# Kernel optimization log

Measured on AMD Instinct MI355X. Metric: run time of the kernel, lower is better.

## Reference

```python
import math
import numpy as np
import jax
import jax.numpy as jnp
from jax import lax

D_MODEL = 1024
BATCH = 16
SEQ = 2048
DEPTH = 4

CTX_LEN = 256
GRID_W = 64
N_GROUPS = 4
GROUP_W = D_MODEL // N_GROUPS
N_HEADS_GROUP = 4
HEAD_DIM = GROUP_W // N_HEADS_GROUP
GQA_KV_HEADS = 2
DIFF_QK_DIM = HEAD_DIM // 2
RWKV_DECAY_LORA = 32
RWKV_A_LORA = 32
RWKV_GATE_LORA = 64
D_FF = -(-8 * D_MODEL // (3 * 256)) * 256
BLOCK_Q = 128
RET_CHUNK = 128
ROPE_THETA = 10000.0
LN_EPS = 1e-5
QK_NORM_EPS = 1e-6
RWKV_GN_EPS = 64e-5
ADA_INIT = 0.5
DEEPNORM_ALPHA = (2 * DEPTH) ** 0.25
DEEPNORM_BETA = (8 * DEPTH) ** -0.25

RWKV_SPLITS = (GROUP_W, GROUP_W, GROUP_W, 2 * RWKV_DECAY_LORA, 2 * RWKV_A_LORA, RWKV_GATE_LORA)
GQA_SPLITS = (GROUP_W, GQA_KV_HEADS * HEAD_DIM, GQA_KV_HEADS * HEAD_DIM)
DIFF_SPLITS = (GROUP_W, GROUP_W, GROUP_W)
RET_SPLITS = (GROUP_W, GROUP_W, GROUP_W, GROUP_W)
IN_SPLITS = (sum(RWKV_SPLITS), sum(GQA_SPLITS), sum(DIFF_SPLITS), sum(RET_SPLITS))
IN_W = sum(IN_SPLITS)


def _split(t, sizes):
    idx = np.cumsum(sizes)[:-1].tolist()
    return jnp.split(t, idx, axis=-1)


def layer_norm(x, g, b, eps=LN_EPS):
    xf = x.astype(jnp.float32)
    mu = jnp.mean(xf, -1, keepdims=True)
    var = jnp.mean(jnp.square(xf - mu), -1, keepdims=True)
    return ((xf - mu) * lax.rsqrt(var + eps) * g + b).astype(x.dtype)


def head_norm(x, eps):
    xf = x.astype(jnp.float32)
    mu = jnp.mean(xf, -1, keepdims=True)
    var = jnp.mean(jnp.square(xf - mu), -1, keepdims=True)
    return (xf - mu) * lax.rsqrt(var + eps)


def rms_norm(x, g, eps=QK_NORM_EPS):
    xf = x.astype(jnp.float32)
    return (xf * lax.rsqrt(jnp.mean(jnp.square(xf), -1, keepdims=True) + eps) * g).astype(x.dtype)


def modulate(h, shift, scale):
    return h * (1.0 + scale) + shift


def grid_positions(T):
    rows = T // GRID_W
    row = jnp.repeat(jnp.arange(rows, dtype=jnp.int32), GRID_W)
    col = jnp.tile(jnp.arange(GRID_W, dtype=jnp.int32), rows)
    return row, col


def rope_1d(x, pos):
    n = x.shape[-1]
    half = n // 2
    inv = ROPE_THETA ** (-jnp.arange(half, dtype=jnp.float32) * 2.0 / n)
    ang = pos.astype(jnp.float32)[:, None] * inv[None, :]
    shape = (pos.shape[0],) + (1,) * (x.ndim - 3) + (half,)
    cos = jnp.cos(ang).reshape(shape)
    sin = jnp.sin(ang).reshape(shape)
    x1, x2 = x[..., :half], x[..., half:]
    return jnp.concatenate([x1 * cos - x2 * sin, x1 * sin + x2 * cos], -1).astype(x.dtype)


def rope_axial(x, row, col):
    h = x.shape[-1] // 2
    return jnp.concatenate([rope_1d(x[..., :h], row), rope_1d(x[..., h:], col)], -1)


def query_blocks(fn, q):
    B, T = q.shape[:2]
    nb = T // BLOCK_Q
    qb = jnp.moveaxis(q.reshape((B, nb, BLOCK_Q) + q.shape[2:]), 1, 0)
    ob = lax.map(fn, qb)
    return jnp.moveaxis(ob, 0, 1).reshape((B, T) + ob.shape[3:])


def centred_shift(p, mu):
    zero = jnp.zeros_like(p[:, :1])
    nb = 0.5 * (jnp.concatenate([zero, p[:, :-1]], 1) + jnp.concatenate([p[:, 1:], zero], 1))
    return p + mu * (nb - p)


def rwkv7_scan(r, w, k, v, a, b, s0):
    xs = tuple(jnp.moveaxis(t.astype(jnp.float32), 2, 0) for t in (r, w, k, v, a, b))

    def step(s, inp):
        r_t, w_t, k_t, v_t, a_t, b_t = inp
        sa = jnp.einsum('dbhvk,dbhk->dbhv', s, a_t)
        s = s * w_t[..., None, :] + sa[..., :, None] * b_t[..., None, :] + v_t[..., :, None] * k_t[..., None, :]
        y = jnp.einsum('dbhvk,dbhk->dbhv', s, r_t)
        return s, y

    s_fin, ys = lax.scan(step, s0, xs)
    return jnp.moveaxis(ys, 0, 2), s_fin


def rwkv_mixer(p, prm, s0):
    w0, w_up, a0, a_up, g_up, k_k, k_a, r_k, ln_g, ln_b = prm
    B, T, _ = p.shape
    H, N = N_HEADS_GROUP, HEAD_DIM
    pr, pk, pv, pw, pa, pg = _split(p, RWKV_SPLITS)
    w = w0 + jnp.einsum('btdr,drc->btdc', jnp.tanh(pw.reshape(B, T, 2, RWKV_DECAY_LORA)), w_up)
    decay = jnp.exp(-jnp.exp((-jax.nn.softplus(-w) - 0.5).astype(jnp.float32)))
    a = jax.nn.sigmoid(a0 + jnp.einsum('btdr,drc->btdc', pa.reshape(B, T, 2, RWKV_A_LORA), a_up))
    g = jax.nn.sigmoid(pg) @ g_up
    kk = (pk * k_k).reshape(B, T, H, N).astype(jnp.float32)
    kk = kk / jnp.maximum(jnp.linalg.norm(kk, axis=-1, keepdims=True), 1e-12)
    k_dir = pk[:, :, None, :] * (1.0 + (a - 1.0) * k_a)
    both = lambda t: jnp.stack([t, jnp.flip(t, 1)])
    per_dir = lambda t: jnp.stack([t[:, :, 0], jnp.flip(t[:, :, 1], 1)]).reshape(2, B, T, H, N)
    r_d = both(pr.reshape(B, T, H, N))
    v_d = both(pv.reshape(B, T, H, N))
    kk_d = both(kk)
    w_d, k_d, a_d = per_dir(decay), per_dir(k_dir), per_dir(a)
    y_d, s_fin = rwkv7_scan(r_d, w_d, k_d, v_d, -kk_d, kk_d * a_d, s0)
    bonus = jnp.sum(r_d * k_d * r_k, -1, keepdims=True) * v_d
    y = y_d[0] + jnp.flip(y_d[1], 1)
    bonus = bonus[0] + jnp.flip(bonus[1], 1)
    out = head_norm(y, RWKV_GN_EPS).reshape(B, T, GROUP_W) * ln_g + ln_b
    out = (out + bonus.reshape(B, T, GROUP_W)) * g
    return out, s_fin


def retention_dir(q, k, v, gamma, s0):
    B, T, H, dk = q.shape
    C = RET_CHUNK
    nc = T // C
    lg = jnp.log(gamma)
    qc = q.reshape(B, nc, C, H, dk).astype(jnp.float32)
    kc = k.reshape(B, nc, C, H, dk).astype(jnp.float32)
    vc = v.reshape(B, nc, C, H, -1).astype(jnp.float32)
    i = jnp.arange(C, dtype=jnp.float32)
    dif = i[:, None] - i[None, :]
    dmat = jnp.where(dif >= 0, jnp.exp(jnp.maximum(dif, 0.0)[None] * lg[:, None, None]), 0.0)
    intra = jnp.einsum('bnhij,bnjhe->bnihe', jnp.einsum('bnihd,bnjhd->bnhij', qc, kc) * dmat, vc)
    k_dec = kc * jnp.exp((C - 1.0 - i)[:, None] * lg[None, :])[:, :, None]
    kv = jnp.einsum('bnjhd,bnjhe->nbhde', k_dec, vc)
    g_chunk = jnp.exp(C * lg)[None, :, None, None]

    def step(R, kv_n):
        return g_chunk * R + kv_n, R

    s_fin, Rs = lax.scan(step, s0, kv)
    q_dec = qc * jnp.exp((i + 1.0)[:, None] * lg[None, :])[:, :, None]
    inter = jnp.einsum('bnihd,nbhde->bnihe', q_dec, Rs)
    return (intra + inter).reshape(B, T, H, -1), s_fin


def retention_mixer(p, pos, s0):
    B, T, _ = p.shape
    H, N = N_HEADS_GROUP, HEAD_DIM
    pq, pk, pv, pg = _split(p, RET_SPLITS)
    q = pq.reshape(B, T, H, N)
    k = pk.reshape(B, T, H, N)
    v = pv.reshape(B, T, H, N)
    if pos is not None:
        q = rope_1d(q, pos)
        k = rope_1d(k, pos)
    k = k * N ** -0.5
    gam_f = 1.0 - 2.0 ** (-5.0 - jnp.arange(H, dtype=jnp.float32))
    gam_b = gam_f[::-1]
    o_f, s_f = retention_dir(q, k, v, gam_f, s0[0])
    o_b, s_b = retention_dir(jnp.flip(q, 1), jnp.flip(k, 1), jnp.flip(v, 1), gam_b, s0[1])
    o = head_norm(o_f + jnp.flip(o_b, 1), LN_EPS).reshape(B, T, GROUP_W)
    return jax.nn.silu(pg) * o, (s_f, s_b)


def gqa_heads(pq, pk, pv, qn, kn, row, col):
    B, T, _ = pq.shape
    q = rms_norm(pq.reshape(B, T, N_HEADS_GROUP, HEAD_DIM), qn)
    k = rms_norm(pk.reshape(B, T, GQA_KV_HEADS, HEAD_DIM), kn)
    v = pv.reshape(B, T, GQA_KV_HEADS, HEAD_DIM)
    if row is not None:
        q = rope_axial(q, row, col)
        k = rope_axial(k, row, col)
    return q, k, v


def gqa_attend(q, k, v):
    B, Tq, H, d = q.shape
    hkv = k.shape[2]
    qg = q.reshape(B, Tq, hkv, H // hkv, d)
    s = jnp.einsum('bqhgd,bkhd->bhgqk', qg, k) * d ** -0.5
    p = jax.nn.softmax(s.astype(jnp.float32), axis=-1).astype(v.dtype)
    return jnp.einsum('bhgqk,bkhd->bqhgd', p, v).reshape(B, Tq, H, d)


def diff_heads(pq, pk, pv, row, col):
    B, T, _ = pq.shape
    q = pq.reshape(B, T, N_HEADS_GROUP, 2, DIFF_QK_DIM)
    k = pk.reshape(B, T, N_HEADS_GROUP, 2, DIFF_QK_DIM)
    v = pv.reshape(B, T, N_HEADS_GROUP, HEAD_DIM)
    if row is not None:
        q = rope_axial(q, row, col)
        k = rope_axial(k, row, col)
    return q, k, v


def diff_attend(q, k, v, lam):
    s = jnp.einsum('bqhmd,bkhmd->bhmqk', q, k) * DIFF_QK_DIM ** -0.5
    p = jax.nn.softmax(s.astype(jnp.float32), axis=-1)
    a = p[:, :, 0] - lam * p[:, :, 1]
    return jnp.einsum('bhqk,bkhe->bqhe', a.astype(v.dtype), v)


def swiglu(h, w1, w2):
    u, gt = jnp.split(h @ w1, 2, axis=-1)
    return (jax.nn.silu(u) * gt) @ w2


def setup_inputs(seed: int = 0) -> dict:
    key = jax.random.key(seed)
    ks = jax.random.split(key, 40)
    f32 = jnp.float32
    L, D, C = DEPTH, D_MODEL, GROUP_W
    nrm = lambda k, shape, s: s * jax.random.normal(k, shape, f32)
    near_one = lambda k, shape: 1.0 + 0.05 * jax.random.normal(k, shape, f32)
    return {
        'x': nrm(ks[0], (BATCH, SEQ, D), 1.0),
        'c': nrm(ks[1], (BATCH, D), 1.0),
        'ctx': nrm(ks[2], (BATCH, CTX_LEN, D), 1.0),
        'c_ctx': nrm(ks[3], (D,), 1.0),
        'ada_w': nrm(ks[4], (L, D, 6 * D), ADA_INIT * D ** -0.5),
        'ada_b': nrm(ks[5], (L, 6 * D), 0.02),
        'w_in': nrm(ks[6], (L, D, IN_W), D ** -0.5),
        'rwkv_mu': jax.random.uniform(ks[7], (L, IN_SPLITS[0]), f32),
        'rwkv_w0': jax.random.uniform(ks[8], (L, 2, C), f32, -6.5, -1.5),
        'rwkv_w_up': nrm(ks[9], (L, 2, RWKV_DECAY_LORA, C), 0.5 * RWKV_DECAY_LORA ** -0.5),
        'rwkv_a0': nrm(ks[10], (L, 2, C), 0.1),
        'rwkv_a_up': nrm(ks[11], (L, 2, RWKV_A_LORA, C), 0.5 * RWKV_A_LORA ** -0.5),
# ... rest of the reference not shown
```

## Files before the change

### kernel.hip

```cpp
#include <hip/hip_runtime.h>
#include <hip/hip_cooperative_groups.h>
#include <cstdio>
#ifndef PROBE
#define PROBE 0
#endif
#ifndef SCAN_PM
#define SCAN_PM 0
#endif
namespace cg = cooperative_groups;

typedef unsigned short u16;
using bf16x8 = __attribute__((ext_vector_type(8))) short;
using f32x16 = __attribute__((ext_vector_type(16))) float;
using u32x4 = __attribute__((ext_vector_type(4))) unsigned;
#define DI __device__ __forceinline__
#define MFMA32(a, b, c) __builtin_amdgcn_mfma_f32_32x32x16_bf16((a), (b), (c), 0, 0, 0)

static constexpr int D = 1024, NBATCH = 16, SEQ = 2048, CTX = 256, TALL = 2304, MALL = 36864, NL = 4;
static constexpr int INW = 3264, INWP = 3328, DFF = 2816;
static constexpr float ALPHA = 1.681792830507429f;
static constexpr float LOG2E = 1.4426950408889634f;
static constexpr int SMEM_BYTES = 79872;
static constexpr int NWCONV = 3200;

struct Params {
  const float *x, *c, *ctx, *c_ctx, *ada_w, *ada_b, *w_in, *rwkv_mu, *rwkv_w0, *rwkv_w_up, *rwkv_a0, *rwkv_a_up,
      *rwkv_g_up, *rwkv_k_k, *rwkv_k_a, *rwkv_r_k, *rwkv_ln_g, *rwkv_ln_b, *gqa_q_norm, *gqa_k_norm, *diff_lambda,
      *diff_norm, *w_out, *post1_g, *post1_b, *ffn_w_in, *ffn_w_out, *post2_g, *post2_b;
  float* out;
  unsigned* counters;
  unsigned* bar;
  unsigned* cucnt;
  float *lamv, *mod, *ropeA, *ropeD, *ropeR, *cbuf;
  u16 *w_in_t, *w_out_t, *ffn_in_t, *ffn_out_t;
  float* zctx;
  u16 *pbuf, *abuf;
  u16* yd;
  u16* vt;
  float* stats;
};

DI u16 f2bf(float x) { unsigned u = __float_as_uint(x); u += 0x7fffu + ((u >> 16) & 1u); return (u16)(u >> 16); }
DI float bf2f(u16 v) { return __uint_as_float(((unsigned)v) << 16); }
typedef __bf16 bf16v2 __attribute__((ext_vector_type(2)));
typedef float f32v2 __attribute__((ext_vector_type(2)));
DI unsigned pack2(float a, float b) { f32v2 v = {a, b}; bf16v2 r = __builtin_convertvector(v, bf16v2); return __builtin_bit_cast(unsigned, r); }
DI int opaque_tid() { int t = threadIdx.x; asm volatile("" : "+v"(t)); return t; }
DI int crow(int i, int h) { return (i & 3) + 8 * (i >> 2) + 4 * h; }
DI float dpp_f(float x, const int ctrl_sel) {
  int v = __float_as_int(x), r;
  if (ctrl_sel == 0) r = __builtin_amdgcn_update_dpp(0, v, 0xB1, 0xF, 0xF, true);
  else if (ctrl_sel == 1) r = __builtin_amdgcn_update_dpp(0, v, 0x4E, 0xF, 0xF, true);
  else r = __builtin_amdgcn_update_dpp(0, v, 0x141, 0xF, 0xF, true);
  return __int_as_float(r);
}
DI float xhalf_max(float x) {
  const auto r_ = __builtin_amdgcn_permlane32_swap(__float_as_uint(x), __float_as_uint(x), false, false);
  return fmaxf(__uint_as_float(r_[0]), __uint_as_float(r_[1]));
}
DI float xhalf_sum(float x) {
  const auto r_ = __builtin_amdgcn_permlane32_swap(__float_as_uint(x), __float_as_uint(x), false, false);
  return __uint_as_float(r_[0]) + __uint_as_float(r_[1]);
}
DI float reduce8(float x) { x += dpp_f(x, 0); x += dpp_f(x, 1); x += dpp_f(x, 2); return x; }
DI float wave_sum(float x) {
  x += dpp_f(x, 0); x += dpp_f(x, 1); x += dpp_f(x, 2);
  x += __int_as_float(__builtin_amdgcn_update_dpp(0, __float_as_int(x), 0x140, 0xF, 0xF, true));
  const int xi = __float_as_int(x);
  const float a = __int_as_float(__builtin_amdgcn_readlane(xi, 0)), b = __int_as_float(__builtin_amdgcn_readlane(xi, 16));
  const float c = __int_as_float(__builtin_amdgcn_readlane(xi, 32)), d = __int_as_float(__builtin_amdgcn_readlane(xi, 48));
  return (a + b) + (c + d);
}
DI float* xrow_ptr(const Params& P, int m) {
  int b = m / TALL, t = m - b * TALL;
  return t < CTX ? P.zctx + ((size_t)(b * CTX + t)) * D : P.out + ((size_t)(b * SEQ + t - CTX)) * D;
}


#define XB_TMO      128
#define XB_XCNT(j)  (256  + 64 * (j))
#define XB_XSUB(j)  (1280 + 64 * (j))
#define XB_XGEN(j)  (2304 + 64 * (j))
#define XB_TOP      3328
#define XB_TOPGEN   3392
#define XCD_BAR_WORDS 3456
#define XB_SPIN_CAP (1u << 20)
#define LAS __attribute__((address_space(3)))
DI unsigned xb_ld(unsigned* p) { return __hip_atomic_load(p, __ATOMIC_RELAXED, __HIP_MEMORY_SCOPE_AGENT); }
DI unsigned xb_add(unsigned* p, unsigned v) { return __hip_atomic_fetch_add(p, v, __ATOMIC_RELAXED, __HIP_MEMORY_SCOPE_AGENT); }
DI unsigned xb_xcc_id() { return (unsigned)__builtin_amdgcn_s_getreg((3 << 11) | 20) & 0xFu; }
#define XB_SPIN(cond, bar) do { unsigned _sp = 0; while (cond) { __builtin_amdgcn_s_sleep(1); \
    if ((++_sp & 255u) == 0u) { if (xb_ld(&(bar)[XB_TMO])) break; if (_sp > XB_SPIN_CAP) { atomicAdd(&(bar)[XB_TMO], 1u); break; } } } } while (0)
struct XcdBarrier { unsigned* bar; unsigned x; volatile LAS unsigned* st; };
DI XcdBarrier xcd_barrier_post(unsigned* bar, volatile LAS unsigned* st) {
  XcdBarrier b; b.bar = bar; b.x = xb_xcc_id(); b.st = st;
  if (threadIdx.x == 0) (void)xb_add(&bar[XB_XCNT(b.x)], 1u);
  return b;
}
DI void xcd_barrier_complete(unsigned* bar, unsigned x, unsigned& nloc, unsigned& nx) {
  const unsigned G = gridDim.x * gridDim.y * gridDim.z;
  unsigned sum, cnt, mine, sp = 0u;
  for (;;) {
    sum = 0u; cnt = 0u; mine = 0u;
#pragma unroll
    for (unsigned j = 0; j < 16; ++j) { const unsigned c = xb_ld(&bar[XB_XCNT(j)]); sum += c; cnt += (c > 0u) ? 1u : 0u; mine = (j == x) ? c : mine; }
    if (sum == G) break;
    __builtin_amdgcn_s_sleep(1);
    if ((++sp & 255u) == 0u) { if (xb_ld(&bar[XB_TMO])) break; if (sp > XB_SPIN_CAP) { atomicAdd(&bar[XB_TMO], 1u); break; } }
  }
  nloc = mine > 0u ? mine : 1u; nx = cnt > 0u ? cnt : 1u;
}
DI void xcd_barrier(const XcdBarrier& b) {
  asm volatile("s_waitcnt vmcnt(0)" ::: "memory");
  __syncthreads();
  if (threadIdx.x == 0) {
    unsigned* bar = b.bar;
    __builtin_amdgcn_s_waitcnt(0);
    unsigned nloc = b.st[0], nx = b.st[1];
    if (nloc == 0u) { xcd_barrier_complete(bar, b.x, nloc, nx); b.st[0] = nloc; b.st[1] = nx; }
    const unsigned old = xb_add(&bar[XB_XSUB(b.x)], 1u);
    const unsigned gen = old / nloc;
    if (old + 1u == (gen + 1u) * nloc) {
      __builtin_amdgcn_fence(__ATOMIC_RELEASE, "agent");
      asm volatile("s_waitcnt vmcnt(0)" ::: "memory");
      const unsigned og = xb_add(&bar[XB_TOP], 1u);
      const unsigned tg = og / nx;
      if (og + 1u == (tg + 1u) * nx) xb_add(&bar[XB_TOPGEN], 1u);
      else XB_SPIN(xb_ld(&bar[XB_TOPGEN]) == tg, bar);
      __builtin_amdgcn_fence(__ATOMIC_ACQUIRE, "agent");
      xb_add(&bar[XB_XGEN(b.x)], 1u);
      asm volatile("s_waitcnt vmcnt(0)" ::: "memory");
    } else {
      XB_SPIN(xb_ld(&bar[XB_XGEN(b.x)]) == gen, bar);
      __builtin_amdgcn_fence(__ATOMIC_ACQUIRE, "agent");
      asm volatile("s_waitcnt vmcnt(0)" ::: "memory");
    }
  }
  __syncthreads();
}

__device__ void wconv_tile(const Params& P, int l, int tile, unsigned char* smem) {
  float* T = (float*)smem;
  const int tid = opaque_tid();
  const float* src; u16* dst; int ldN, ldK, k0, n0; int kind;
  if (tile < 832) { kind = 0; int nt = tile >> 4, kt = tile & 15; src = P.w_in + (size_t)l * D * INW; ldN = INW; dst = P.w_in_t; ldK = D; k0 = kt * 64; n0 = nt * 64; }
  else if (tile < 1088) { kind = 1; int t = tile - 832; int nt = t >> 4, kt = t & 15; src = P.w_out + (size_t)l * D * D; ldN = D; dst = P.w_out_t; ldK = D; k0 = kt * 64; n0 = nt * 64; }
  else if (tile < 2496) { kind = 2; int t = tile - 1088; int nt = t >> 4, kt = t & 15; src = P.ffn_w_in + (size_t)l * D * (2 * DFF); ldN = 2 * DFF; dst = P.ffn_in_t; ldK = D; k0 = kt * 64; n0 = nt * 64; }
  else { kind = 3; int t = tile - 2496; int nt = t / 44, kt = t - nt * 44; src = P.ffn_w_out + (size_t)l * DFF * D; ldN = D; dst = P.ffn_out_t; ldK = DFF; k0 = kt * 64; n0 = nt * 64; }
  const int j = tid & 63, g = tid >> 6;
  int scol;
  bool zero = false;
  if (kind == 2) { int blk = n0 >> 7, w = (n0 >> 6) & 1; int hb = blk * 64 + w * 32; scol = (j < 32) ? hb + j : DFF + hb + (j - 32); }
  else { scol = n0 + j; if (kind == 0 && scol >= INW) zero = true; }
#pragma unroll 4
  for (int i = 0; i < 16; ++i) {
    int kr = g + 4 * i;
    T[kr * 65 + j] = zero ? 0.f : src[(size_t)(k0 + kr) * ldN + scol];
  }
  __syncthreads();
#pragma unroll 4
  for (int i = 0; i < 16; ++i) {
    int jr = g + 4 * i;
    dst[(size_t)(n0 + jr) * ldK + k0 + j] = f2bf(T[j * 65 + jr]);
  }
  __syncthreads();
}

__device__ void phase0(const Params& P, unsigned char* smem, int bid, int nb) {
  const int tid = opaque_tid();
  const int total = 384 + 256 + 1;
  for (int item = bid; item < total; item += nb) {
    if (item < 384) {
      const int l = item / 96, col0 = (item - l * 96) * 64;
      float* sc = (float*)smem;
      for (int i = tid; i < 17 * 1024; i += 256) {
        int r = i >> 10, k = i & 1023;
        float v = r < 16 ? P.c[r * 1024 + k] : P.c_ctx[k];
        sc[i] = v / (1.f + expf(-v));
      }
      __syncthreads();
      const int col = tid & 63, kq = tid >> 6;
      float acc[17];
#pragma unroll
      for (int r = 0; r < 17; ++r) acc[r] = 0.f;
      const float* w = P.ada_w + ((size_t)l * 1024 + kq * 256) * 6144 + col0 + col;
#pragma unroll 2
      for (int k = 0; k < 256; k += 4) {
        float w0 = w[(size_t)(k + 0) * 6144], w1 = w[(size_t)(k + 1) * 6144], w2 = w[(size_t)(k + 2) * 6144], w3 = w[(size_t)(k + 3) * 6144];
#pragma unroll
        for (int r = 0; r < 17; ++r) {
          float4 s = *(const float4*)(sc + r * 1024 + kq * 256 + k);
          acc[r] += s.x * w0 + s.y * w1 + s.z * w2 + s.w * w3;
        }
      }
      __syncthreads();
      float* red = (float*)smem;
#pragma unroll
      for (int r = 0; r < 17; ++r) red[(kq * 17 + r) * 64 + col] = acc[r];
      __syncthreads();
      for (int i = tid; i < 17 * 64; i += 256) {
        int r = i >> 6, cc = i & 63;
        float s = red[(0 * 17 + r) * 64 + cc] + red[(1 * 17 + r) * 64 + cc] + red[(2 * 17 + r) * 64 + cc] + red[(3 * 17 + r) * 64 + cc];
        P.mod[((size_t)(l * 17 + r)) * 6144 + col0 + cc] = s + P.ada_b[l * 6144 + col0 + cc];
      }
      __syncthreads();
    } else if (item < 384 + 256) {
      int e = (item - 384) * 256 + tid;
      int pos = e >> 5, i = e & 31;
      double inv = pow(10000.0, -2.0 * (double)i / 64.0);
      double ang = (double)pos * inv;
      P.ropeR[e * 2] = (float)cos(ang);
      P.ropeR[e * 2 + 1] = (float)sin(ang);
    } else {
      for (int e = tid; e < 64 * 16; e += 256) {
        int pos = e >> 4, i = e & 15;
        double ang = (double)pos * pow(10000.0, -2.0 * (double)i / 32.0);
        P.ropeA[e * 2] = (float)cos(ang); P.ropeA[e * 2 + 1] = (float)sin(ang);
      }
      for (int e = tid; e < 64 * 8; e += 256) {
        int pos = e >> 3, i = e & 7;
        double ang = (double)pos * pow(10000.0, -2.0 * (double)i / 16.0);
        P.ropeD[e * 2] = (float)cos(ang); P.ropeD[e * 2 + 1] = (float)sin(ang);
      }
      if (tid < NL) {
        const float* dl = P.diff_lambda + tid * 128;
        float s1 = 0.f, s2 = 0.f;
        for (int i = 0; i < 32; ++i) { s1 += dl[i] * dl[32 + i]; s2 += dl[64 + i] * dl[96 + i]; }
        float li = (float)(0.8 - 0.6 * exp(-0.3 * (double)tid));
        P.lamv[tid * 2] = expf(s1) - expf(s2) + li;
        P.lamv[tid * 2 + 1] = li;
      }
    }
  }
}

__device__ void phase_prep(const Params& P, int l, int mode, int bid, int nb, const int dummy = 0) {
  const int tid = opaque_tid();
  const int lane = tid & 63, wave = tid >> 6;
  const bool latent_only = (mode == 2) || (mode == 1 && l == NL - 1);
  const bool do_ln = !(mode == 0 && l == 0);
  const float* lg = P.post1_g; const float* lb = P.post1_b;
  if (mode == 0) { if (l > 0) { lg = P.post2_g + (l - 1) * D; lb = P.post2_b + (l - 1) * D; } }
  else if (mode == 1) { lg = P.post1_g + l * D; lb = P.post1_b + l * D; }
  else { lg = P.post2_g + (NL - 1) * D; lb = P.post2_b + (NL - 1) * D; }
  const int shofs = (mode == 0) ? 0 : 3 * D, scofs = shofs + D;
  const int mstep = nb * 4;
  int mn = bid * 4 + wave;
  while (mn < MALL && latent_only && (mn % TALL) < CTX) mn += mstep;
  float4 nv0 = make_float4(0.f, 0.f, 0.f, 0.f), nv1 = nv0, nv2 = nv0, nv3 = nv0;
  if (mn < MALL) {
    const int b = mn / TALL, t = mn - b * TALL; const bool isctx = t < CTX;
    const float* src = do_ln ? (isctx ? P.zctx + ((size_t)(b * CTX + t)) * D : P.out + ((size_t)(b * SEQ + t - CTX)) * D)
                             : (isctx ? P.ctx + ((size_t)(b * CTX + t)) * D : P.x + ((size_t)(b * SEQ + t - CTX)) * D);
    nv0 = *(const float4*)(src + lane * 4); nv1 = *(const float4*)(src + 256 + lane * 4); nv2 = *(const float4*)(src + 512 + lane * 4); nv3 = *(const float4*)(src + 768 + lane * 4);
  }
  while (mn < MALL) {
    const int m = mn;
    const int b = m / TALL, t = m - b * TALL;
    const bool isctx = t < CTX;
    float* xr = isctx ? P.zctx + ((size_t)(b * CTX + t)) * D : P.out + ((size_t)(b * SEQ + t - CTX)) * D;
    float4 v[4];
    v[0] = nv0; v[1] = nv1; v[2] = nv2; v[3] = nv3;
    mn += mstep;
    while (mn < MALL && latent_only && (mn % TALL) < CTX) mn += mstep;
    if (mn < MALL) {
      const int b2 = mn / TALL, t2 = mn - b2 * TALL; const bool c2 = t2 < CTX;
      const float* src = do_ln ? (c2 ? P.zctx + ((size_t)(b2 * CTX + t2)) * D : P.out + ((size_t)(b2 * SEQ + t2 - CTX)) * D)
                               : (c2 ? P.ctx + ((size_t)(b2 * CTX + t2)) * D : P.x + ((size_t)(b2 * SEQ + t2 - CTX)) * D);
      nv0 = *(const float4*)(src + lane * 4); nv1 = *(const float4*)(src + 256 + lane * 4); nv2 = *(const float4*)(src + 512 + lane * 4); nv3 = *(const float4*)(src + 768 + lane * 4);
    }
    float4 v0s[4];
    if (dummy) {
#pragma unroll
      for (int i = 0; i < 4; ++i) v0s[i] = v[i];
    }
    if (do_ln) {
      float s = 0.f;
#pragma unroll
      for (int i = 0; i < 4; ++i) s += v[i].x + v[i].y + v[i].z + v[i].w;
      const float mean = wave_sum(s) * (1.f / 1024.f);
      float q = 0.f;
#pragma unroll
      for (int i = 0; i < 4; ++i) { v[i].x -= mean; v[i].y -= mean; v[i].z -= mean; v[i].w -= mean; q += v[i].x * v[i].x + v[i].y * v[i].y + v[i].z * v[i].z + v[i].w * v[i].w; }
      const float rstd = rsqrtf(wave_sum(q) * (1.f / 1024.f) + 1e-5f);
      if (mode != 2 && lane == 0) *(float2*)(P.stats + (size_t)m * 2) = make_float2(mean, rstd);
#pragma unroll
      for (int i = 0; i < 4; ++i) {
        float4 g4 = *(const float4*)(lg + i * 256 + lane * 4), b4 = *(const float4*)(lb + i * 256 + lane * 4);
        v[i].x = v[i].x * rstd * g4.x + b4.x; v[i].y = v[i].y * rstd * g4.y + b4.y; v[i].z = v[i].z * rstd * g4.z + b4.z; v[i].w = v[i].w * rstd * g4.w + b4.w;
      }
    }
    if (dummy) {
#pragma unroll
      for (int i = 0; i < 4; ++i) { asm volatile("" :: "v"(v[i].x), "v"(v[i].y), "v"(v[i].z), "v"(v[i].w)); v[i] = v0s[i]; }
    }
    if (mode == 2 || dummy) {
#pragma unroll
      for (int i = 0; i < 4; ++i) *(float4*)(xr + i * 256 + lane * 4) = v[i];
    }
    if (mode != 2) {
      const int modrow = isctx ? 16 : b;
// ... 496 lines not shown
          _Pragma("unroll") for (int kt = 0; kt < 2; ++kt) \
            _Pragma("unroll") for (int i = 0; i < 16; ++i) st[kt][i] -= delta; \
          _Pragma("unroll") for (int dt = 0; dt < 2; ++dt) \
            _Pragma("unroll") for (int i = 0; i < 16; ++i) O[mp][dt][i] *= alpha; \
        } \
      } \
      _Pragma("unroll") for (int kt = 0; kt < 2; ++kt) { \
        if (KIND != 2) { \
          f32v2 ps2 = {0.f, 0.f}; \
          _Pragma("unroll") for (int i = 0; i < 16; i += 2) { \
            const float p0 = __builtin_amdgcn_exp2f(st[kt][i]), p1 = __builtin_amdgcn_exp2f(st[kt][i + 1]); \
            st[kt][i] = p0; st[kt][i + 1] = p1; ps2 += (f32v2){p0, p1}; } \
          lsum[mp] += ps2.x + ps2.y; \
        } else if (rmode != 0) { \
          const float rf_ = kt ? rff * ckf : rff, rb_ = kt ? rbb * ckb : rbb; \
          _Pragma("unroll") for (int i = 0; i < 16; ++i) st[kt][i] *= rf_ * cf[i] + rb_ * cb[i]; \
        } else { \
          const int kbase = t * 64 - (isctx ? 0 : 256); \
          _Pragma("unroll") for (int i = 0; i < 16; ++i) { \
            const int df = iq - (kbase + kt * 32 + crow(i, h)); \
            const float e = __builtin_amdgcn_exp2f(df > 0 ? (float)df * lgf : (float)(-df) * lgb); \
            st[kt][i] *= (df == 0) ? 2.f : e; \
          } \
        } \
        _Pragma("unroll") for (int s = 0; s < 2; ++s) { \
          u32x4 pbu; \
          pbu[0] = pack2(st[kt][8 * s + 0], st[kt][8 * s + 1]); pbu[1] = pack2(st[kt][8 * s + 2], st[kt][8 * s + 3]); \
          pbu[2] = pack2(st[kt][8 * s + 4], st[kt][8 * s + 5]); pbu[3] = pack2(st[kt][8 * s + 6], st[kt][8 * s + 7]); \
          const bf16x8 pbv = __builtin_bit_cast(bf16x8, pbu); \
          _Pragma("unroll") for (int dt = 0; dt < 2; ++dt) { \
            const bf16x8 vfv = *(const bf16x8*)(v_ + (dt * 32 + r) * 72 + kt * 32 + s * 16 + 8 * h);     \
            O[mp][dt] = MFMA32(vfv, pbv, O[mp][dt]); \
          } \
        } \
      } \
      } }
    ATT_LOAD(x, 0);
    ATT_STORE(x, 0);
    __syncthreads();
    for (int tt = 0; tt < ntiles; ++tt) {
      const int cur = tt & 1;
      if (tt + 1 < ntiles) ATT_LOAD(x, tt + 1);
      ATT_COMPUTE(tt, cur);
      if (tt + 1 < ntiles) ATT_STORE(x, cur ^ 1);
      __syncthreads();
    }
#undef ATT_LOAD
#undef ATT_STORE
#undef ATT_COMPUTE
    if (KIND == 0) {
      const float inv = 1.f / (lsum[0] + __shfl_xor(lsum[0], 32));
#pragma unroll
      for (int dt = 0; dt < 2; ++dt)
#pragma unroll
        for (int i = 0; i < 16; ++i) o[dt][i] = O[0][dt][i] * inv;
    } else if (KIND == 1) {
      const float inv0 = 1.f / (lsum[0] + __shfl_xor(lsum[0], 32));
      const float inv1 = P.lamv[l * 2] / (lsum[NMAP - 1] + __shfl_xor(lsum[NMAP - 1], 32));
#pragma unroll
      for (int dt = 0; dt < 2; ++dt)
#pragma unroll
        for (int i = 0; i < 16; ++i) o[dt][i] = O[0][dt][i] * inv0 - O[NMAP - 1][dt][i] * inv1;
    } else {
#pragma unroll
      for (int dt = 0; dt < 2; ++dt)
#pragma unroll
        for (int i = 0; i < 16; ++i) o[dt][i] = O[0][dt][i];
    }
  }
  if (KIND == 1) {
    float ss = 0.f;
#pragma unroll
    for (int dt = 0; dt < 2; ++dt)
#pragma unroll
      for (int i = 0; i < 16; ++i) ss += o[dt][i] * o[dt][i];
    ss += __shfl_xor(ss, 32);
    const float sc = rsqrtf(ss * (1.f / 64.f) + 1e-6f) * (1.f - P.lamv[l * 2 + 1]);
#pragma unroll
    for (int dt = 0; dt < 2; ++dt)
#pragma unroll
      for (int i = 0; i < 16; ++i) o[dt][i] *= sc * P.diff_norm[l * 64 + dt * 32 + crow(i, h)];
  } else if (KIND == 2) {
    float s = 0.f;
#pragma unroll
    for (int dt = 0; dt < 2; ++dt)
#pragma unroll
      for (int i = 0; i < 16; ++i) s += o[dt][i];
    s += __shfl_xor(s, 32);
    const float mean = s * (1.f / 64.f);
    float q = 0.f;
#pragma unroll
    for (int dt = 0; dt < 2; ++dt)
#pragma unroll
      for (int i = 0; i < 16; ++i) { const float x = o[dt][i] - mean; o[dt][i] = x; q += x * x; }
    q += __shfl_xor(q, 32);
    const float rstd = rsqrtf(q * (1.f / 64.f) + 1e-5f);
#pragma unroll
    for (int dt = 0; dt < 2; ++dt)
#pragma unroll
      for (int g = 0; g < 4; ++g) {
        const int d0 = dt * 32 + 8 * g + 4 * h;
        const uint2 gt = *(const uint2*)(P.pbuf + (size_t)tq * INW + 3008 + hh * 64 + d0);
        const float g0 = bf2f((u16)(gt.x & 0xffff)), g1 = bf2f((u16)(gt.x >> 16)), g2 = bf2f((u16)(gt.y & 0xffff)), g3 = bf2f((u16)(gt.y >> 16));
        o[dt][4 * g + 0] *= rstd * g0 / (1.f + __expf(-g0));
        o[dt][4 * g + 1] *= rstd * g1 / (1.f + __expf(-g1));
        o[dt][4 * g + 2] *= rstd * g2 / (1.f + __expf(-g2));
        o[dt][4 * g + 3] *= rstd * g3 / (1.f + __expf(-g3));
      }
  }
#pragma unroll
  for (int dt = 0; dt < 2; ++dt)
#pragma unroll
    for (int g = 0; g < 4; ++g) {
      const int d0 = dt * 32 + 8 * g + 4 * h;
      uint2 w;
      w.x = pack2(o[dt][4 * g], o[dt][4 * g + 1]);
      w.y = pack2(o[dt][4 * g + 2], o[dt][4 * g + 3]);
      *(uint2*)(P.abuf + (size_t)tq * D + ycol + d0) = w;
    }
}

__device__ void phase_mixers(const Params& P, int l, unsigned char* smem, int cbase = 0, int mode = 0) {
  __shared__ int s_item;
  const int natt = (mode == 1 || mode == 3) ? 0 : 3072 + (l < NL - 1 ? 384 : 0);
  unsigned* qatt = P.counters + cbase + l;
  unsigned* qscan = P.counters + cbase + 16 + l;
  if (threadIdx.x == 0) {
    const unsigned key = xb_xcc_id() * 256u + ((unsigned)__builtin_amdgcn_s_getreg((6 << 11) | (8 << 6) | 4) & 0x7Fu);
    const unsigned slot = atomicAdd(P.cucnt + key, 1u);
    int it = -1;
    if ((slot & 1u) == 0u && mode != 2) { it = (int)atomicAdd(qscan, 1u); if (it >= 256) it = -1; }
    s_item = it;
  }
  __syncthreads();
  {
    const int it = s_item;
    __syncthreads();
    if (it >= 0) scan_item(P, l, it, smem, (mode == 3) ? (8 | SCAN_PM) : 0);
  }
  for (;;) {
    if (threadIdx.x == 0) s_item = (int)atomicAdd(qatt, 1u);
    __syncthreads();
    const int item = s_item;
    __syncthreads();
    if (item >= natt) break;
    int idx = item;
    int kind, b, hh, qb; bool isctx;
    if (idx < 3072) { kind = idx >> 10; kind = (kind == 0) ? 1 : (kind == 1 ? 0 : 2); int rem = idx & 1023; b = rem >> 6; hh = (rem >> 4) & 3; qb = rem & 15; isctx = false; }
    else { idx -= 3072; kind = idx >> 7; int rem = idx & 127; b = rem >> 3; hh = (rem >> 1) & 3; qb = rem & 1; isctx = true; }
    if (kind == 0) attn_item<0>(P, l, b, hh, qb, isctx, smem);
    else if (kind == 1) attn_item<1>(P, l, b, hh, qb, isctx, smem);
    else attn_item<2>(P, l, b, hh, qb, isctx, smem);
  }
  for (;;) {
    if (threadIdx.x == 0) s_item = (int)atomicAdd(qscan, 1u);
    __syncthreads();
    const int item = s_item;
    __syncthreads();
    if (item >= 256 || mode == 2 || mode == 3) break;
    scan_item(P, l, item, smem);
  }
}

__device__ void phase_rwkv_combine(const Params& P, int l, unsigned char* smem, int bid, int nb) {
  float* sg = (float*)smem;
  const int tid = opaque_tid(), wave = tid >> 6, c = tid;
  float gup[64];
#pragma unroll
  for (int r = 0; r < 64; ++r) gup[r] = P.rwkv_g_up[((size_t)(l * 64 + r)) * 256 + c];
  const float lng = P.rwkv_ln_g[l * 256 + c], lnb = P.rwkv_ln_b[l * 256 + c], mu_v = P.rwkv_mu[l * 960 + 512 + c];
  const float mu_g = P.rwkv_mu[l * 960 + 896 + (tid & 63)];
  const bool latent_only = (l == NL - 1);
  for (int tile = bid; tile < MALL / 16; tile += nb) {
    const int m0 = tile * 16, b = m0 / TALL, t0 = m0 - b * TALL;
    const bool isctx = t0 < CTX;
    if (latent_only && isctx) continue;
    const int seglo = b * TALL + (isctx ? 0 : CTX), seghi = b * TALL + (isctx ? CTX : TALL);
#pragma unroll
    for (int i = 0; i < 4; ++i) {
      const int idx = tid + 256 * i, tok = idx >> 6, r = idx & 63;
      const int m = m0 + tok;
      const u16* pp = P.pbuf + (size_t)m * INW + 896 + r;
      const float pc = bf2f(pp[0]);
      const float pm = (m - 1 >= seglo) ? bf2f(*(pp - INW)) : 0.f;
      const float pn = (m + 1 < seghi) ? bf2f(*(pp + INW)) : 0.f;
      const float ps = pc + mu_g * (0.5f * (pm + pn) - pc);
      sg[tok * 64 + r] = 1.f / (1.f + expf(-ps));
    }
    __syncthreads();
#pragma unroll 1
    for (int tq4 = 0; tq4 < 16; tq4 += 4) {
      float ya[4], yb[4], pcv[4], pmv[4], pnv[4], csa[4], csb[4];
#pragma unroll
      for (int u = 0; u < 4; ++u) {
        const int m = m0 + tq4 + u;
        ya[u] = bf2f(P.yd[((size_t)m) * 256 + c]); yb[u] = bf2f(P.yd[((size_t)(MALL + m)) * 256 + c]);
        const u16* pv = P.pbuf + (size_t)m * INW + 512 + c;
        pcv[u] = bf2f(pv[0]);
        pmv[u] = (m - 1 >= seglo) ? bf2f(*(pv - INW)) : 0.f;
        pnv[u] = (m + 1 < seghi) ? bf2f(*(pv + INW)) : 0.f;
        csa[u] = P.cbuf[((size_t)m) * 4 + wave]; csb[u] = P.cbuf[((size_t)(MALL + m)) * 4 + wave];
      }
#pragma unroll
      for (int u = 0; u < 4; ++u) {
        const int tok = tq4 + u, m = m0 + tok;
        float gacc = 0.f;
#pragma unroll
        for (int r = 0; r < 64; r += 4) {
          const float4 s4 = *(const float4*)(sg + tok * 64 + r);
          gacc += s4.x * gup[r] + s4.y * gup[r + 1] + s4.z * gup[r + 2] + s4.w * gup[r + 3];
        }
        const float y = ya[u] + yb[u];
        const float mean = wave_sum(y) * (1.f / 64.f);
        const float dd = y - mean;
        const float var = wave_sum(dd * dd) * (1.f / 64.f);
        const float yn = dd * rsqrtf(var + 64e-5f) * lng + lnb;
        const float vs = pcv[u] + mu_v * (0.5f * (pmv[u] + pnv[u]) - pcv[u]);
        P.abuf[(size_t)m * D + c] = f2bf((yn + (csa[u] + csb[u]) * vs) * gacc);
      }
    }
    __syncthreads();
  }
}

__device__ void run_phase(const Params& P, int ph, unsigned char* smem, int bid, int nb, const XcdBarrier* xbp) {
  if (ph == 1 + 9 * NL) { phase_prep(P, NL - 1, 2, bid, nb); return; }
  const int l = (ph - 1) / 9, s = (ph - 1) - l * 9;
  const bool last = (l == NL - 1);
  switch (s) {
    case 0:
      phase_prep(P, l, 0, bid, nb);
      for (int t = bid; t < NWCONV; t += nb) wconv_tile(P, l, t, smem);
      break;
    case 1:
      phase_gemm<EPI_P, false>(P, l, P.abuf, P.w_in_t, D, INWP / 128, smem, bid, nb);
#if PROBE == 1 || PROBE == 13
      phase_gemm<EPI_P, false>(P, l, P.abuf, P.w_in_t, D, INWP / 128, smem, bid, nb);
#elif PROBE == 14
      phase_gemm<EPI_P, false>(P, l, P.abuf, P.w_in_t, D, INWP / 128, smem, bid, nb, 2);
#elif PROBE == 15
      phase_gemm<EPI_P, false>(P, l, P.abuf, P.w_in_t, D, INWP / 128, smem, bid, nb, 3);
#endif
      break;
    case 2:
      phase_attnprep(P, l, smem, bid, nb);
#if PROBE == 9
      phase_attnprep(P, l, smem, bid, nb, 1);
#endif
      break;
    case 3:
      phase_mixers(P, l, smem);
#if PROBE == 6
      xcd_barrier(*xbp);
      phase_mixers(P, l, smem, 32);
#elif PROBE == 2
      xcd_barrier(*xbp);
      phase_mixers(P, l, smem, 32, 1);
#elif PROBE == 3
      xcd_barrier(*xbp);
      phase_mixers(P, l, smem, 32, 2);
#elif PROBE == 8
      xcd_barrier(*xbp);
      phase_mixers(P, l, smem, 32, 3);
#endif
      break;
    case 4:
      phase_rwkv_combine(P, l, smem, bid, nb);
#if PROBE == 5
      phase_rwkv_combine(P, l, smem, bid, nb);
#endif
      break;
    case 5:
      if (last) phase_gemm<EPI_RES1, true>(P, l, P.abuf, P.w_out_t, D, D / 128, smem, bid, nb);
      else phase_gemm<EPI_RES1, false>(P, l, P.abuf, P.w_out_t, D, D / 128, smem, bid, nb);
#if PROBE == 11
      phase_gemm<EPI_RES1, false>(P, l, P.abuf, P.w_out_t, D, D / 128, smem, bid, nb, 1);
#endif
      break;
    case 6:
      phase_prep(P, l, 1, bid, nb);
#if PROBE == 10
      phase_prep(P, l, 1, bid, nb, 1);
#endif
      break;
    case 7:
      if (last) phase_gemm<EPI_SWIGLU, true>(P, l, P.abuf, P.ffn_in_t, D, (2 * DFF) / 128, smem, bid, nb);
      else phase_gemm<EPI_SWIGLU, false>(P, l, P.abuf, P.ffn_in_t, D, (2 * DFF) / 128, smem, bid, nb);
#if PROBE == 1
      phase_gemm<EPI_SWIGLU, false>(P, l, P.abuf, P.ffn_in_t, D, (2 * DFF) / 128, smem, bid, nb);
#endif
      break;
    case 8:
      if (last) phase_gemm<EPI_RES2, true>(P, l, P.pbuf, P.ffn_out_t, DFF, D / 128, smem, bid, nb);
      else phase_gemm<EPI_RES2, false>(P, l, P.pbuf, P.ffn_out_t, DFF, D / 128, smem, bid, nb);
#if PROBE == 12
      phase_gemm<EPI_RES2, false>(P, l, P.pbuf, P.ffn_out_t, DFF, D / 128, smem, bid, nb, 1);
#elif PROBE == 16
      phase_gemm<EPI_RES2, false>(P, l, P.pbuf, P.ffn_out_t, DFF, D / 128, smem, bid, nb, 3);
#endif
      break;
  }
}

__global__ void __launch_bounds__(256, 2) fwd_megakernel(Params P, int ph_begin, int ph_end) {
  __shared__ __attribute__((aligned(16))) unsigned char smem[SMEM_BYTES];
  __shared__ uint4 xb_words;
  cg::grid_group grid = cg::this_grid();
  const int bid = blockIdx.x, nb = gridDim.x;
  if (threadIdx.x == 0) xb_words = make_uint4(0u, 0u, 0u, 0u);
  __syncthreads();
  (void)xcd_barrier_post(P.bar, (volatile LAS unsigned*)&xb_words);
  phase0(P, smem, bid, nb);
#if PROBE == 17
  phase0(P, smem, bid, nb);
#endif
  if (ph_end < 0) grid.sync();
  {
    XcdBarrier xb0; xb0.bar = P.bar; xb0.x = xb_xcc_id(); xb0.st = (volatile LAS unsigned*)&xb_words;
    xcd_barrier(xb0);
  }
  for (int ph = ph_begin + 1; ph < ph_end; ++ph) {
    XcdBarrier xb; xb.bar = P.bar; xb.x = xb_xcc_id(); xb.st = (volatile LAS unsigned*)&xb_words;
    run_phase(P, ph, smem, bid, nb, &xb);
    if (ph + 1 < ph_end) xcd_barrier(xb);
#if PROBE == 4
    xcd_barrier(xb); xcd_barrier(xb);
#endif
  }
}

extern "C" void kernel_launch(void* const* d_in, const int* in_sizes, int n_in, void* d_out, int out_size, void* d_ws,
                              size_t ws_size, hipStream_t stream) {
  Params P{};
  const float** pp = (const float**)&P;
  for (int i = 0; i < 29; ++i) pp[i] = (const float*)d_in[i];
  P.out = (float*)d_out;
  char* ws = (char*)d_ws;
  size_t off = 0;
  auto take = [&](size_t bytes) { char* p = ws + off; off += (bytes + 255) & ~(size_t)255; return p; };
  P.counters = (unsigned*)take(256);
  P.bar = (unsigned*)take(XCD_BAR_WORDS * 4);
  P.cucnt = (unsigned*)take(4096 * 4);
  P.lamv = (float*)take(256);
  P.mod = (float*)take((size_t)NL * 17 * 6144 * 4);
  P.ropeA = (float*)take(64 * 16 * 2 * 4);
  P.ropeD = (float*)take(64 * 8 * 2 * 4);
  P.ropeR = (float*)take(2048 * 32 * 2 * 4);
  P.cbuf = (float*)take((size_t)2 * MALL * 4 * 4);
  P.w_in_t = (u16*)take((size_t)INWP * D * 2);
  P.w_out_t = (u16*)take((size_t)D * D * 2);
  P.ffn_in_t = (u16*)take((size_t)2 * DFF * D * 2);
  P.ffn_out_t = (u16*)take((size_t)D * DFF * 2);
  P.zctx = (float*)take((size_t)NBATCH * CTX * D * 4);
  P.pbuf = (u16*)take((size_t)MALL * INW * 2);
  P.abuf = (u16*)take((size_t)MALL * D * 2);
  P.yd = (u16*)take((size_t)2 * MALL * 256 * 2);
  P.vt = (u16*)take((size_t)NBATCH * 10 * 64 * TALL * 2);
  P.stats = (float*)take((size_t)MALL * 2 * 4);
  if (off > ws_size) fprintf(stderr, "workspace too small: need %zu have %zu\n", off, ws_size);

  static int grid_blocks = 0;
  if (!grid_blocks) {
    int dev = 0, cus = 0, per_cu = 0;
    (void)hipGetDevice(&dev);
    (void)hipDeviceGetAttribute(&cus, hipDeviceAttributeMultiprocessorCount, dev);
    (void)hipOccupancyMaxActiveBlocksPerMultiprocessor(&per_cu, fwd_megakernel, 256, 0);
    if (per_cu > 2) per_cu = 2;
    if (per_cu < 1) per_cu = 1;
    grid_blocks = cus * per_cu;
  }
  (void)hipMemsetAsync(P.counters, 0, 256 + XCD_BAR_WORDS * 4 + 4096 * 4, stream);
  int ph_begin = 0, ph_end = 2 + 9 * NL;
  void* args[] = {&P, &ph_begin, &ph_end};
  hipError_t e = hipLaunchCooperativeKernel((void*)fwd_megakernel, dim3(grid_blocks), dim3(256), args, 0, stream);
  if (e != hipSuccess) fprintf(stderr, "cooperative launch failed: %s (grid %d)\n", hipGetErrorString(e), grid_blocks);
}
```

Measured before the change: 10.55 ms.

## Double-buffer converted weights and prefetch next layer's conversion during mixer phase

The weight transpose/bf16 conversion for layer l+1 now runs inside the mixer phase of layer l, after the attention work queue drains, using a dynamic work counter. Converted weight buffers are double-buffered by layer parity so the next layer's weights can be written while the current ones are still in use. Only layer 0 converts in its prep phase. The aim is to hide conversion cost in the load-imbalanced tail of the mixer phase, at the cost of twice the weight workspace and reliance on the counters at offsets 24+l being zeroed.

Result: no change. 10.45 ms (-0.9%).

```diff
diff --git a/kernel.hip b/kernel.hip
--- a/kernel.hip
+++ b/kernel.hip
@@ -22,6 +22,7 @@
 static constexpr float LOG2E = 1.4426950408889634f;
 static constexpr int SMEM_BYTES = 79872;
 static constexpr int NWCONV = 3200;
+static constexpr size_t WIN_E = (size_t)3328 * 1024, WOUT_E = (size_t)1024 * 1024, FIN_E = (size_t)5632 * 1024, FOUT_E = (size_t)1024 * 2816;
 
 struct Params {
   const float *x, *c, *ctx, *c_ctx, *ada_w, *ada_b, *w_in, *rwkv_mu, *rwkv_w0, *rwkv_w_up, *rwkv_a0, *rwkv_a_up,
@@ -143,10 +144,10 @@
   float* T = (float*)smem;
   const int tid = opaque_tid();
   const float* src; u16* dst; int ldN, ldK, k0, n0; int kind;
-  if (tile < 832) { kind = 0; int nt = tile >> 4, kt = tile & 15; src = P.w_in + (size_t)l * D * INW; ldN = INW; dst = P.w_in_t; ldK = D; k0 = kt * 64; n0 = nt * 64; }
-  else if (tile < 1088) { kind = 1; int t = tile - 832; int nt = t >> 4, kt = t & 15; src = P.w_out + (size_t)l * D * D; ldN = D; dst = P.w_out_t; ldK = D; k0 = kt * 64; n0 = nt * 64; }
-  else if (tile < 2496) { kind = 2; int t = tile - 1088; int nt = t >> 4, kt = t & 15; src = P.ffn_w_in + (size_t)l * D * (2 * DFF); ldN = 2 * DFF; dst = P.ffn_in_t; ldK = D; k0 = kt * 64; n0 = nt * 64; }
-  else { kind = 3; int t = tile - 2496; int nt = t / 44, kt = t - nt * 44; src = P.ffn_w_out + (size_t)l * DFF * D; ldN = D; dst = P.ffn_out_t; ldK = DFF; k0 = kt * 64; n0 = nt * 64; }
+  if (tile < 832) { kind = 0; int nt = tile >> 4, kt = tile & 15; src = P.w_in + (size_t)l * D * INW; ldN = INW; dst = P.w_in_t + (l & 1) * WIN_E; ldK = D; k0 = kt * 64; n0 = nt * 64; }
+  else if (tile < 1088) { kind = 1; int t = tile - 832; int nt = t >> 4, kt = t & 15; src = P.w_out + (size_t)l * D * D; ldN = D; dst = P.w_out_t + (l & 1) * WOUT_E; ldK = D; k0 = kt * 64; n0 = nt * 64; }
+  else if (tile < 2496) { kind = 2; int t = tile - 1088; int nt = t >> 4, kt = t & 15; src = P.ffn_w_in + (size_t)l * D * (2 * DFF); ldN = 2 * DFF; dst = P.ffn_in_t + (l & 1) * FIN_E; ldK = D; k0 = kt * 64; n0 = nt * 64; }
+  else { kind = 3; int t = tile - 2496; int nt = t / 44, kt = t - nt * 44; src = P.ffn_w_out + (size_t)l * DFF * D; ldN = D; dst = P.ffn_out_t + (l & 1) * FOUT_E; ldK = DFF; k0 = kt * 64; n0 = nt * 64; }
   const int j = tid & 63, g = tid >> 6;
   int scol;
   bool zero = false;
@@ -949,6 +950,16 @@
     else if (kind == 1) attn_item<1>(P, l, b, hh, qb, isctx, smem);
     else attn_item<2>(P, l, b, hh, qb, isctx, smem);
   }
+  if (l + 1 < NL && mode == 0) {
+    for (;;) {
+      if (threadIdx.x == 0) s_item = (int)atomicAdd(P.counters + 24 + l, 1u);
+      __syncthreads();
+      const int t = s_item;
+      __syncthreads();
+      if (t >= NWCONV) break;
+      wconv_tile(P, l + 1, t, smem);
+    }
+  }
   for (;;) {
     if (threadIdx.x == 0) s_item = (int)atomicAdd(qscan, 1u);
     __syncthreads();
@@ -1027,16 +1038,16 @@
   switch (s) {
     case 0:
       phase_prep(P, l, 0, bid, nb);
-      for (int t = bid; t < NWCONV; t += nb) wconv_tile(P, l, t, smem);
+      if (l == 0) for (int t = bid; t < NWCONV; t += nb) wconv_tile(P, l, t, smem);
       break;
     case 1:
-      phase_gemm<EPI_P, false>(P, l, P.abuf, P.w_in_t, D, INWP / 128, smem, bid, nb);
+      phase_gemm<EPI_P, false>(P, l, P.abuf, P.w_in_t + (l & 1) * WIN_E, D, INWP / 128, smem, bid, nb);
 #if PROBE == 1 || PROBE == 13
-      phase_gemm<EPI_P, false>(P, l, P.abuf, P.w_in_t, D, INWP / 128, smem, bid, nb);
+      phase_gemm<EPI_P, false>(P, l, P.abuf, P.w_in_t + (l & 1) * WIN_E, D, INWP / 128, smem, bid, nb);
 #elif PROBE == 14
-      phase_gemm<EPI_P, false>(P, l, P.abuf, P.w_in_t, D, INWP / 128, smem, bid, nb, 2);
+      phase_gemm<EPI_P, false>(P, l, P.abuf, P.w_in_t + (l & 1) * WIN_E, D, INWP / 128, smem, bid, nb, 2);
 #elif PROBE == 15
-      phase_gemm<EPI_P, false>(P, l, P.abuf, P.w_in_t, D, INWP / 128, smem, bid, nb, 3);
+      phase_gemm<EPI_P, false>(P, l, P.abuf, P.w_in_t + (l & 1) * WIN_E, D, INWP / 128, smem, bid, nb, 3);
 #endif
       break;
     case 2:
@@ -1068,10 +1079,10 @@
 #endif
       break;
     case 5:
-      if (last) phase_gemm<EPI_RES1, true>(P, l, P.abuf, P.w_out_t, D, D / 128, smem, bid, nb);
-      else phase_gemm<EPI_RES1, false>(P, l, P.abuf, P.w_out_t, D, D / 128, smem, bid, nb);
+      if (last) phase_gemm<EPI_RES1, true>(P, l, P.abuf, P.w_out_t + (l & 1) * WOUT_E, D, D / 128, smem, bid, nb);
+      else phase_gemm<EPI_RES1, false>(P, l, P.abuf, P.w_out_t + (l & 1) * WOUT_E, D, D / 128, smem, bid, nb);
 #if PROBE == 11
-      phase_gemm<EPI_RES1, false>(P, l, P.abuf, P.w_out_t, D, D / 128, smem, bid, nb, 1);
+      phase_gemm<EPI_RES1, false>(P, l, P.abuf, P.w_out_t + (l & 1) * WOUT_E, D, D / 128, smem, bid, nb, 1);
 #endif
       break;
     case 6:
@@ -1081,19 +1092,19 @@
 #endif
       break;
     case 7:
-      if (last) phase_gemm<EPI_SWIGLU, true>(P, l, P.abuf, P.ffn_in_t, D, (2 * DFF) / 128, smem, bid, nb);
-      else phase_gemm<EPI_SWIGLU, false>(P, l, P.abuf, P.ffn_in_t, D, (2 * DFF) / 128, smem, bid, nb);
+      if (last) phase_gemm<EPI_SWIGLU, true>(P, l, P.abuf, P.ffn_in_t + (l & 1) * FIN_E, D, (2 * DFF) / 128, smem, bid, nb);
+      else phase_gemm<EPI_SWIGLU, false>(P, l, P.abuf, P.ffn_in_t + (l & 1) * FIN_E, D, (2 * DFF) / 128, smem, bid, nb);
 #if PROBE == 1
-      phase_gemm<EPI_SWIGLU, false>(P, l, P.abuf, P.ffn_in_t, D, (2 * DFF) / 128, smem, bid, nb);
+      phase_gemm<EPI_SWIGLU, false>(P, l, P.abuf, P.ffn_in_t + (l & 1) * FIN_E, D, (2 * DFF) / 128, smem, bid, nb);
 #endif
       break;
     case 8:
-      if (last) phase_gemm<EPI_RES2, true>(P, l, P.pbuf, P.ffn_out_t, DFF, D / 128, smem, bid, nb);
-      else phase_gemm<EPI_RES2, false>(P, l, P.pbuf, P.ffn_out_t, DFF, D / 128, smem, bid, nb);
+      if (last) phase_gemm<EPI_RES2, true>(P, l, P.pbuf, P.ffn_out_t + (l & 1) * FOUT_E, DFF, D / 128, smem, bid, nb);
+      else phase_gemm<EPI_RES2, false>(P, l, P.pbuf, P.ffn_out_t + (l & 1) * FOUT_E, DFF, D / 128, smem, bid, nb);
 #if PROBE == 12
-      phase_gemm<EPI_RES2, false>(P, l, P.pbuf, P.ffn_out_t, DFF, D / 128, smem, bid, nb, 1);
+      phase_gemm<EPI_RES2, false>(P, l, P.pbuf, P.ffn_out_t + (l & 1) * FOUT_E, DFF, D / 128, smem, bid, nb, 1);
 #elif PROBE == 16
-      phase_gemm<EPI_RES2, false>(P, l, P.pbuf, P.ffn_out_t, DFF, D / 128, smem, bid, nb, 3);
+      phase_gemm<EPI_RES2, false>(P, l, P.pbuf, P.ffn_out_t + (l & 1) * FOUT_E, DFF, D / 128, smem, bid, nb, 3);
 #endif
       break;
   }
@@ -1144,10 +1155,10 @@
   P.ropeD = (float*)take(64 * 8 * 2 * 4);
   P.ropeR = (float*)take(2048 * 32 * 2 * 4);
   P.cbuf = (float*)take((size_t)2 * MALL * 4 * 4);
-  P.w_in_t = (u16*)take((size_t)INWP * D * 2);
-  P.w_out_t = (u16*)take((size_t)D * D * 2);
-  P.ffn_in_t = (u16*)take((size_t)2 * DFF * D * 2);
-  P.ffn_out_t = (u16*)take((size_t)D * DFF * 2);
+  P.w_in_t = (u16*)take(WIN_E * 2 * 2);
+  P.w_out_t = (u16*)take(WOUT_E * 2 * 2);
+  P.ffn_in_t = (u16*)take(FIN_E * 2 * 2);
+  P.ffn_out_t = (u16*)take(FOUT_E * 2 * 2);
   P.zctx = (float*)take((size_t)NBATCH * CTX * D * 4);
   P.pbuf = (u16*)take((size_t)MALL * INW * 2);
   P.abuf = (u16*)take((size_t)MALL * D * 2);
```
